# Optimization experiments

Measured on AMD Instinct MI355X. Metric: run time of the kernel, lower is better.

Reference implementation:

```python
"""Two-layer hybrid diffusion backbone over latent tokens with an un-noised context prefix.

Each layer is a single sandwich-normalised, adaLN-modulated mixer sub-layer whose mixing
width is split into two parallel head groups that read the same normalised input:
  group A: bidirectional Griffin RG-LRU (width-4 directional short conv + gated linear recurrence),
  group B: Conformer convolution module (GLU -> axial depthwise conv width 31 -> LayerNorm -> swish).
Each group is multiplied by its own SiLU gate path (Mamba-style widening); the groups are
concatenated and passed through one output projection.

Inputs:  x (BATCH, SEQ, D_MODEL), c (BATCH, D_MODEL), ctx (BATCH, CTX_LEN, D_MODEL), c_ctx (D_MODEL,)
         plus per-layer parameters stacked on a leading DEPTH axis.
Output:  latent stream (BATCH, SEQ, D_MODEL).
"""
import jax, jax.numpy as jnp
from jax import lax

D_MODEL = 1024
BATCH = 2
SEQ = 8192
DEPTH = 2

GRID_W = 64
CTX_LEN = 256
N_DIR = 2
LRU_WIDTH = 512
LRU_HEADS = 8
LRU_HEAD_DIM = LRU_WIDTH // LRU_HEADS
LRU_CONV = 4
LRU_C = 8.0
CONV_WIDTH = 512
CONV_K = 31
CONV_PAD = CONV_K // 2
MIX_WIDTH = LRU_WIDTH + CONV_WIDTH
IN_WIDTH = 2 * LRU_WIDTH + 3 * CONV_WIDTH
EPS = 1e-6


def rms_norm(x, g):
    xf = x.astype(jnp.float32)
    y = xf * lax.rsqrt(jnp.mean(xf * xf, axis=-1, keepdims=True) + EPS)
    return (y * g.astype(jnp.float32)).astype(x.dtype)


def layer_norm(x, g, b):
    xf = x.astype(jnp.float32)
    xc = xf - jnp.mean(xf, axis=-1, keepdims=True)
    var = jnp.mean(xc * xc, axis=-1, keepdims=True)
    return (xc * lax.rsqrt(var + EPS) * g.astype(jnp.float32) + b.astype(jnp.float32)).astype(x.dtype)


def depthwise_conv1d(u, taps, pad):
    return lax.conv_general_dilated(
        u, taps[:, None, :].astype(u.dtype), window_strides=(1,), padding=[pad],
        dimension_numbers=('NWC', 'WIO', 'NWC'), feature_group_count=u.shape[-1])


def rglru_coeffs(v, w_r, b_r, w_i, b_i, lam):
    bn, t, _ = v.shape
    vh = v.reshape(bn, t, LRU_HEADS, LRU_HEAD_DIM)
    r = jax.nn.sigmoid((jnp.einsum('bthi,hij->bthj', vh, w_r).reshape(bn, t, LRU_WIDTH) + b_r).astype(jnp.float32))
    i = jax.nn.sigmoid((jnp.einsum('bthi,hij->bthj', vh, w_i).reshape(bn, t, LRU_WIDTH) + b_i).astype(jnp.float32))
    log_a = -LRU_C * r * jax.nn.softplus(-lam.astype(jnp.float32))
    a = jnp.exp(log_a)
    b = jnp.sqrt(-jnp.expm1(2.0 * log_a)) * (i * v.astype(jnp.float32))
    return a, b


def linear_scan(a, b, h0, reverse):
    if reverse:
        a = jnp.flip(a, axis=1)
        b = jnp.flip(b, axis=1)

    def combine(left, right):
        return (left[0] * right[0], right[0] * left[1] + right[1])

    a_cum, h = lax.associative_scan(combine, (a, b), axis=1)
    h = h + a_cum * h0[:, None, :]
    h_last = h[:, -1]
    if reverse:
        h = jnp.flip(h, axis=1)
    return h, h_last


def rglru_branch(vc_in, vx_in, conv_w, conv_b, w_r, b_r, w_i, b_i, lam):
    out_c = jnp.zeros(vc_in.shape, jnp.float32)
    out_x = jnp.zeros(vx_in.shape, jnp.float32)
    for d in range(N_DIR):
        pad = (LRU_CONV - 1, 0) if d == 0 else (0, LRU_CONV - 1)
        vc = depthwise_conv1d(vc_in, conv_w[d], pad) + conv_b[d]
        ac, bc = rglru_coeffs(vc, w_r[d], b_r[d], w_i[d], b_i[d], lam[d])
        h0 = jnp.zeros((vc.shape[0], LRU_WIDTH), jnp.float32)
        hc, hc_last = linear_scan(ac, bc, h0, reverse=(d == 1))
        vx = depthwise_conv1d(vx_in, conv_w[d], pad) + conv_b[d]
        ax, bx = rglru_coeffs(vx, w_r[d], b_r[d], w_i[d], b_i[d], lam[d])
        hx, _ = linear_scan(ax, bx, hc_last, reverse=(d == 1))
        out_c = out_c + hc
        out_x = out_x + hx
    return out_c, out_x


def conformer_latent(val, glu, dw_w, dw_b, ln_g, ln_b, rows):
    v = val * jax.nn.sigmoid(glu)
    bn = v.shape[0]
    half = CONV_WIDTH // 2
    grid = v.reshape(bn, rows, GRID_W, CONV_WIDTH)
    taps_h = dw_w[:, :half][None, :, None, :].astype(v.dtype)
    taps_v = dw_w[:, half:][:, None, None, :].astype(v.dtype)
    yh = lax.conv_general_dilated(grid[..., :half], taps_h, (1, 1), [(0, 0), (CONV_PAD, CONV_PAD)],
                                  dimension_numbers=('NHWC', 'HWIO', 'NHWC'), feature_group_count=half)
    yv = lax.conv_general_dilated(grid[..., half:], taps_v, (1, 1), [(CONV_PAD, CONV_PAD), (0, 0)],
                                  dimension_numbers=('NHWC', 'HWIO', 'NHWC'), feature_group_count=half)
    y = jnp.concatenate([yh, yv], axis=-1).reshape(bn, rows * GRID_W, CONV_WIDTH) + dw_b
    return jax.nn.silu(layer_norm(y, ln_g, ln_b))


def conformer_context(val, glu, dw_w, dw_b, ln_g, ln_b):
    v = val * jax.nn.sigmoid(glu)
    y = depthwise_conv1d(v, dw_w, (CONV_PAD, CONV_PAD)) + dw_b
    return jax.nn.silu(layer_norm(y, ln_g, ln_b))


def hybrid_layer(x, xc, c_act, cctx_act, w_mod, b_mod, g_pre, g_post, w_in, conv_a_w, conv_a_b,
                 w_rgate, b_rgate, w_igate, b_igate, lru_lambda, dw_w, dw_b, ln_g, ln_b, w_out,
                 rows, update_ctx):
    mod_x = (c_act @ w_mod + b_mod)[:, None, :]
    mod_c = (cctx_act @ w_mod + b_mod)[None, None, :]
    shift_x, scale_x, gate_x = jnp.split(mod_x, 3, axis=-1)
    shift_c, scale_c, gate_c = jnp.split(mod_c, 3, axis=-1)

    hx = rms_norm(x, g_pre) * (1.0 + scale_x) + shift_x
    hc = rms_norm(xc, g_pre) * (1.0 + scale_c) + shift_c

    splits = [LRU_WIDTH, 2 * LRU_WIDTH, 2 * LRU_WIDTH + CONV_WIDTH, 2 * LRU_WIDTH + 2 * CONV_WIDTH]
    ux = hx @ w_in
    a_val_x, a_gate_x, b_val_x, b_glu_x, b_gate_x = jnp.split(ux, splits, axis=-1)
    if update_ctx:
        uc = hc @ w_in
        a_val_c, a_gate_c, b_val_c, b_glu_c, b_gate_c = jnp.split(uc, splits, axis=-1)
    else:
        a_val_c = hc @ w_in[:, :LRU_WIDTH]

    rec_c, rec_x = rglru_branch(a_val_c, a_val_x, conv_a_w, conv_a_b, w_rgate, b_rgate,
                                w_igate, b_igate, lru_lambda)
    conv_x = conformer_latent(b_val_x, b_glu_x, dw_w, dw_b, ln_g, ln_b, rows)

    mix_x = jnp.concatenate([rec_x.astype(x.dtype) * jax.nn.silu(a_gate_x),
                             conv_x * jax.nn.silu(b_gate_x)], axis=-1) @ w_out
    x = x + gate_x * rms_norm(mix_x, g_post)

    if update_ctx:
        conv_c = conformer_context(b_val_c, b_glu_c, dw_w, dw_b, ln_g, ln_b)
        mix_c = jnp.concatenate([rec_c.astype(xc.dtype) * jax.nn.silu(a_gate_c),
                                 conv_c * jax.nn.silu(b_gate_c)], axis=-1) @ w_out
        xc = xc + gate_c * rms_norm(mix_c, g_post)
    return x, xc


def setup_inputs(seed: int = 0) -> dict:
    key = jax.random.key(seed)
    ks = jax.random.split(key, 24)
    D = D_MODEL
    f32 = jnp.float32
    nrm = lambda k, shape, s: jax.random.normal(k, shape, f32) * s
    x = nrm(ks[0], (BATCH, SEQ, D), 1.0)
    c = nrm(ks[1], (BATCH, D), 1.0)
    ctx = nrm(ks[2], (BATCH, CTX_LEN, D), 1.0)
    c_ctx = nrm(ks[3], (D,), 1.0)
    w_mod = nrm(ks[4], (DEPTH, D, 3 * D), 0.5 * D ** -0.5)
    b_mod = nrm(ks[5], (DEPTH, 3 * D), 0.02)
    g_pre = 1.0 + nrm(ks[6], (DEPTH, D), 0.02)
    g_post = 1.0 + nrm(ks[7], (DEPTH, D), 0.02)
    w_in = nrm(ks[8], (DEPTH, D, IN_WIDTH), D ** -0.5)
    conv_a_w = nrm(ks[9], (DEPTH, N_DIR, LRU_CONV, LRU_WIDTH), LRU_CONV ** -0.5)
    conv_a_b = nrm(ks[10], (DEPTH, N_DIR, LRU_WIDTH), 0.02)
    w_rgate = nrm(ks[11], (DEPTH, N_DIR, LRU_HEADS, LRU_HEAD_DIM, LRU_HEAD_DIM), LRU_HEAD_DIM ** -0.5)
    b_rgate = nrm(ks[12], (DEPTH, N_DIR, LRU_WIDTH), 0.02)
    w_igate = nrm(ks[13], (DEPTH, N_DIR, LRU_HEADS, LRU_HEAD_DIM, LRU_HEAD_DIM), LRU_HEAD_DIM ** -0.5)
    b_igate = nrm(ks[14], (DEPTH, N_DIR, LRU_WIDTH), 0.02)
    u = jax.random.uniform(ks[15], (DEPTH, N_DIR, LRU_WIDTH), f32, 0.9, 0.999)
    a0 = u ** (1.0 / LRU_C)
    lru_lambda = jnp.log(a0) - jnp.log1p(-a0)
    dw_w = nrm(ks[16], (DEPTH, CONV_K, CONV_WIDTH), CONV_K ** -0.5)
    dw_b = nrm(ks[17], (DEPTH, CONV_WIDTH), 0.02)
    ln_g = 1.0 + nrm(ks[18], (DEPTH, CONV_WIDTH), 0.02)
    ln_b = nrm(ks[19], (DEPTH, CONV_WIDTH), 0.02)
    w_out = nrm(ks[20], (DEPTH, MIX_WIDTH, D), MIX_WIDTH ** -0.5)
    return {"x": x, "c": c, "ctx": ctx, "c_ctx": c_ctx, "w_mod": w_mod, "b_mod": b_mod,
            "g_pre": g_pre, "g_post": g_post, "w_in": w_in, "conv_a_w": conv_a_w,
            "conv_a_b": conv_a_b, "w_rgate": w_rgate, "b_rgate": b_rgate, "w_igate": w_igate,
            "b_igate": b_igate, "lru_lambda": lru_lambda, "dw_w": dw_w, "dw_b": dw_b,
            "ln_g": ln_g, "ln_b": ln_b, "w_out": w_out}


def reference(x, c, ctx, c_ctx, w_mod, b_mod, g_pre, g_post, w_in, conv_a_w, conv_a_b,
              w_rgate, b_rgate, w_igate, b_igate, lru_lambda, dw_w, dw_b, ln_g, ln_b, w_out):
    rows = x.shape[1] // GRID_W
    c_act = jax.nn.silu(c)
    cctx_act = jax.nn.silu(c_ctx)
    xc = ctx
    for l in range(DEPTH):
        x, xc = hybrid_layer(x, xc, c_act, cctx_act, w_mod[l], b_mod[l], g_pre[l], g_post[l], w_in[l],
                             conv_a_w[l], conv_a_b[l], w_rgate[l], b_rgate[l], w_igate[l], b_igate[l],
                             lru_lambda[l], dw_w[l], dw_b[l], ln_g[l], ln_b[l], w_out[l],
                             rows, update_ctx=(l < DEPTH - 1))
    return x
```

## Files before the change

kernel.hip:

```cpp
#include <hip/hip_runtime.h>
#include <hip/hip_cooperative_groups.h>
#include <cstdio>
#include <cstdint>
namespace cg = cooperative_groups;
#define MK_PER_PHASE 0
namespace pg8 {
#define PG8_LAS __attribute__((address_space(3)))
typedef unsigned short bf16_t;
typedef short bf16x8 __attribute__((ext_vector_type(8)));
typedef float f32x4 __attribute__((ext_vector_type(4)));
typedef unsigned u32x4 __attribute__((ext_vector_type(4)));
constexpr int BM = 256, BK = 64, HALF = 128, HTB = HALF * BK * 2  , STAGE_BYTES = 8 * HTB, NXCD = 8, WGM = 8;

__host__ __device__ __forceinline__ int lds_byte(int r, int c) { const int st = (r >> 4) * 2 + (c >> 5), rr = r & 15, cc = c & 31, ob = rr * 64 + cc * 2; return st * 1024 + (ob ^ (((ob >> 9) & 1) << 5)); }
__host__ __device__ __forceinline__ void stage_rc(int b, int& R, int& C) { const int st = b / 1024, sb = b % 1024, swz = sb ^ (((sb >> 9) & 1) << 5); R = (st >> 1) * 16 + swz / 64; C = (st & 1) * 32 + (swz % 64) / 2; }
__host__ __device__ __forceinline__ int perm32(int rho) { const int n = rho >> 4, i = rho & 15; return 8 * (i >> 2) + 4 * n + (i & 3); }

struct Unit { int pm, pn; };
struct Gemm { const bf16_t* A; const bf16_t* Bt; int M, N, K; };

struct StaticOrder {
    int nM, nN, nwg, G, c;
    __host__ __device__ void init(int M, int N, int G_, int c_) { nM = M / BM; nN = N / BM; nwg = nM * nN; G = G_; c = c_; }
    __host__ __device__ bool next(int i, Unit& u) const {
// ... 153 lines not shown
constexpr size_t WS_END = 255 * MiB;

constexpr int LDS_BYTES = 158720;
constexpr int MISC_OFF = 157696;

#define LAS __attribute__((address_space(3)))
typedef unsigned short bf16;
typedef unsigned v4u __attribute__((ext_vector_type(4)));
typedef unsigned v2u __attribute__((ext_vector_type(2)));
typedef float f32x4 __attribute__((ext_vector_type(4)));
typedef short bf16x8 __attribute__((ext_vector_type(8)));
typedef float f32x2v __attribute__((ext_vector_type(2)));
#define LDS_WAIT() asm volatile("s_waitcnt lgkmcnt(0)" ::: "memory")

__device__ __forceinline__ unsigned f2bf(float f) { unsigned u = __builtin_bit_cast(unsigned, f); return (u + 0x7fffu + ((u >> 16) & 1u)) >> 16; }
__device__ __forceinline__ unsigned pk2(float lo, float hi) { return f2bf(lo) | (f2bf(hi) << 16); }
__device__ __forceinline__ unsigned cvtpk(float lo, float hi) { unsigned r; asm volatile("v_cvt_pk_bf16_f32 %0, %1, %2" : "=v"(r) : "v"(lo), "v"(hi)); return r; }
__device__ __forceinline__ float bflo(unsigned u) { return __builtin_bit_cast(float, u << 16); }
__device__ __forceinline__ float bfhi(unsigned u) { return __builtin_bit_cast(float, u & 0xffff0000u); }
__device__ __forceinline__ float sigmoidf_(float x) { return 1.0f / (1.0f + __expf(-x)); }
__device__ __forceinline__ float siluf_(float x) { return x * __builtin_amdgcn_rcpf(1.0f + __builtin_amdgcn_exp2f(-1.44269504f * x)); }
__device__ __forceinline__ float wave_sum(float v) {
#pragma unroll
    for (int o = 1; o < 64; o <<= 1) v += __shfl_xor(v, o);
    return v;
}

struct Args {
    const float* in[21]; float* out; unsigned char* ws; int ph_lo, ph_hi, coop, pad;
};
enum { I_X = 0, I_C, I_CTX, I_CCTX, I_WMOD, I_BMOD, I_GPRE, I_GPOST, I_WIN, I_CAW, I_CAB, I_WR, I_BR, I_WI, I_BI, I_LAM, I_DWW, I_DWB, I_LNG, I_LNB, I_WOUT };

namespace pg8 {
struct EpiU {
    static constexpr bool PERM = true, AFTER_DRAIN = false;
    bf16_t* O;
    __device__ __forceinline__ void operator()(const f32x4 (&acc)[2][2][4][2], const Unit& u, int wr, int wc, int fr, int fq) const {
        const int row0 = u.pm * BM + wr * 64 + fr;
        if (u.pn >= 4 && u.pn < 8) {
            const int col0 = 1024 + 128 * (u.pn - 4) + wc * 32 + 8 * fq;
#pragma unroll
            for (int ai = 0; ai < 2; ++ai)
#pragma unroll
                for (int m = 0; m < 4; ++m) { f32x4 v0 = acc[ai][0][m][0], v1 = acc[ai][0][m][1]; const f32x4 g0 = acc[ai][1][m][0], g1 = acc[ai][1][m][1];
#pragma unroll
                    for (int e = 0; e < 4; ++e) { v0[e] = v0[e] * __builtin_amdgcn_rcpf(1.0f + __builtin_amdgcn_exp2f(-1.44269504f * g0[e])); v1[e] = v1[e] * __builtin_amdgcn_rcpf(1.0f + __builtin_amdgcn_exp2f(-1.44269504f * g1[e])); }
                    u32x4 w; w.x = cvt_pk_bf16(v0[0], v0[1]); w.y = cvt_pk_bf16(v0[2], v0[3]); w.z = cvt_pk_bf16(v1[0], v1[1]); w.w = cvt_pk_bf16(v1[2], v1[3]);
                    *(u32x4*)(O + (size_t)(row0 + ai * HALF + m * 16) * 2560 + col0) = w; }
            return;
        }
        const int col0 = u.pn * BM + wc * 32 + 8 * fq;
        const bool act = (u.pn == 2 || u.pn == 3 || u.pn >= 8);
#pragma unroll
        for (int ai = 0; ai < 2; ++ai)
#pragma unroll
            for (int m = 0; m < 4; ++m) { bf16_t* rowp = O + (size_t)(row0 + ai * HALF + m * 16) * 2560 + col0;
#pragma unroll
                for (int bj = 0; bj < 2; ++bj) { f32x4 v0 = acc[ai][bj][m][0], v1 = acc[ai][bj][m][1];
                    if (act) {
#pragma unroll
                        for (int e = 0; e < 4; ++e) { v0[e] = v0[e] * __builtin_amdgcn_rcpf(1.0f + __builtin_amdgcn_exp2f(-1.44269504f * v0[e])); v1[e] = v1[e] * __builtin_amdgcn_rcpf(1.0f + __builtin_amdgcn_exp2f(-1.44269504f * v1[e])); }
                    }
                    u32x4 w; w.x = cvt_pk_bf16(v0[0], v0[1]); w.y = cvt_pk_bf16(v0[2], v0[3]); w.z = cvt_pk_bf16(v1[0], v1[1]); w.w = cvt_pk_bf16(v1[2], v1[3]);
                    *(u32x4*)(rowp + bj * HALF) = w; } }
    }
};
struct EpiMix {
    static constexpr bool PERM = true, AFTER_DRAIN = false;
    bf16_t* O; float* ssq;
    __device__ __forceinline__ void operator()(const f32x4 (&acc)[2][2][4][2], const Unit& u, int wr, int wc, int fr, int fq) const {
        const int col0 = u.pn * BM + wc * 32 + 8 * fq;
#pragma unroll
        for (int ai = 0; ai < 2; ++ai)
#pragma unroll
            for (int m = 0; m < 4; ++m) { const int r = u.pm * BM + ai * HALF + wr * 64 + m * 16 + fr; bf16_t* rowp = O + (size_t)r * 1024 + col0; float s = 0.f;
#pragma unroll
                for (int bj = 0; bj < 2; ++bj) { const f32x4 v0 = acc[ai][bj][m][0], v1 = acc[ai][bj][m][1];
                    s += ((v0[0] * v0[0] + v0[1] * v0[1]) + (v0[2] * v0[2] + v0[3] * v0[3])) + ((v1[0] * v1[0] + v1[1] * v1[1]) + (v1[2] * v1[2] + v1[3] * v1[3]));
                    u32x4 w; w.x = cvt_pk_bf16(v0[0], v0[1]); w.y = cvt_pk_bf16(v0[2], v0[3]); w.z = cvt_pk_bf16(v1[0], v1[1]); w.w = cvt_pk_bf16(v1[2], v1[3]);
                    *(u32x4*)(rowp + bj * HALF) = w; }
                s += __shfl_xor(s, 16); s += __shfl_xor(s, 32);
                if (fq == 0) ssq[(size_t)r * 16 + u.pn * 4 + wc] = s; }
    }
};
}

__device__ __forceinline__ void p0_transpose_item(const float* W, int K, int N, bf16* WT, LAS float* scr, int item, int lane, bool glu_remap) {
    const int nblk = N / 32, kb = item / nblk, nb = item % nblk, k0 = 64 * kb, n0 = 32 * nb;
    int nd = n0;
    if (glu_remap) { if (n0 >= 1024 && n0 < 1536) nd = 1024 + 256 * ((n0 - 1024) >> 7) + ((n0 - 1024) & 127); else if (n0 >= 1536 && n0 < 2048) nd = 1024 + 256 * ((n0 - 1536) >> 7) + 128 + ((n0 - 1536) & 127); }
#pragma unroll 8
    for (int i = 0; i < 32; ++i) { const int kk = 2 * i + (lane >> 5); scr[kk * 33 + (lane & 31)] = W[(size_t)(k0 + kk) * N + n0 + (lane & 31)]; }
    LDS_WAIT(); asm volatile("" ::: "memory");
    const int c = lane & 7;
#pragma unroll
    for (int j = 0; j < 4; ++j) { const int n = (lane >> 3) + 8 * j; const LAS float* s = scr + (8 * c) * 33 + n;
        v4u o; o.x = pk2(s[0 * 33], s[1 * 33]); o.y = pk2(s[2 * 33], s[3 * 33]); o.z = pk2(s[4 * 33], s[5 * 33]); o.w = pk2(s[6 * 33], s[7 * 33]);
        *(v4u*)(WT + (size_t)(nd + n) * K + k0 + 8 * c) = o; }
    LDS_WAIT(); asm volatile("" ::: "memory");
}

__device__ __forceinline__ void p0_prologue(const Args& a, LAS unsigned char* lds, int tid, int lane, int wave) {
    const int G = gridDim.x, bx = blockIdx.x;
    unsigned char* ws = a.ws;
    {
        LAS float* part = (LAS float*)lds;
        float* MOD = (float*)(ws + WS_MOD);
        const float* c = a.in[I_C]; const float* cctx = a.in[I_CCTX];
        for (int un = bx; un < 192; un += G) {
            const int l = un / 96, n0 = (un % 96) * 32, cq = tid & 7, ks = tid >> 3;
            const float* wm = a.in[I_WMOD] + (size_t)l * 1024 * 3072 + n0 + cq * 4;
            f32x4 acc0 = {0.f, 0.f, 0.f, 0.f}, acc1 = acc0, acc2 = acc0;
#pragma unroll 4
            for (int kk = 0; kk < 16; ++kk) { const int k = ks * 16 + kk; const f32x4 w = *(const f32x4*)(wm + (size_t)k * 3072);
                const float a0 = siluf_(c[k]), a1 = siluf_(c[1024 + k]), a2 = siluf_(cctx[k]);
// ... 20 lines not shown
            for (int j = 0; j < 8; ++j) e[j] = W[(k0 + j) * 64 + col];
            v4u o; o.x = pk2(e[0], e[1]); o.y = pk2(e[2], e[3]); o.z = pk2(e[4], e[5]); o.w = pk2(e[6], e[7]);
            GWF[idx] = o;
        }
    }
    {
        LAS float* scr = (LAS float*)(lds + wave * 16384);
        const int gw = bx * NWAVES + wave, NGW = G * NWAVES;
        constexpr int I_1 = (1024 / 64) * (NIN / 32), I_2 = (1024 / 64) * (1024 / 32), NITEMS = 2 * (I_1 + I_2);
        bf16* BT1 = (bf16*)(ws + WS_BT1); bf16* BT2 = (bf16*)(ws + WS_BT2);
        for (int it = gw; it < NITEMS; it += NGW) {
            int r = it;
            if (r < I_1) { p0_transpose_item(a.in[I_WIN], 1024, NIN, BT1, scr, r, lane, true); continue; } r -= I_1;
            if (r < I_1) { p0_transpose_item(a.in[I_WIN] + (size_t)1024 * NIN, 1024, NIN, BT1 + (size_t)NIN * 1024, scr, r, lane, true); continue; } r -= I_1;
            if (r < I_2) { p0_transpose_item(a.in[I_WOUT], 1024, 1024, BT2, scr, r, lane, false); continue; } r -= I_2;
            p0_transpose_item(a.in[I_WOUT] + (size_t)1024 * 1024, 1024, 1024, BT2 + (size_t)1024 * 1024, scr, r, lane, false);
        }
    }
}

__device__ __forceinline__ void norm_phase(const Args& a, int mode, int lane, int wave) {
    unsigned char* ws = a.ws;
    const float* MOD = (const float*)(ws + WS_MOD); bf16* H = (bf16*)(ws + WS_H);
    const int gw = blockIdx.x * NWAVES + wave, NGW = gridDim.x * NWAVES;
    const int nrows = (mode == 2) ? MLAT : MROWS, ln = (mode == 0) ? 0 : 1;
    for (int row = gw; row < nrows; row += NGW) {
        const int vsel = row < MLAT ? (row >> 13) : 2;
        const float* src = row < MLAT ? a.in[I_X] + (size_t)row * 1024 : a.in[I_CTX] + (size_t)(row - MLAT) * 1024;
        f32x4 v[4];
#pragma unroll
        for (int j = 0; j < 4; ++j) v[j] = *((const f32x4*)src + lane + 64 * j);
#pragma unroll 1
        for (int lu = 0; lu < mode; ++lu) {
            const bf16* MIX = (const bf16*)(ws + WS_MIX) + (size_t)lu * MROWS * 1024; const float* SSQ = (const float*)(ws + (lu ? WS_SSQ1 : WS_SSQ));
            const float sp = lane < 16 ? SSQ[(size_t)row * 16 + lane] : 0.f;
            const float rstd = rsqrtf(wave_sum(sp) * (1.0f / 1024.0f) + EPSF);
            const float* gate = MOD + (lu * 3 + vsel) * 3072 + 2048; const float* gp = a.in[I_GPOST] + lu * 1024;
#pragma unroll
            for (int j = 0; j < 4; ++j) { const v2u mq = *((const v2u*)(MIX + (size_t)row * 1024) + lane + 64 * j); const f32x4 mx = {bflo(mq.x), bfhi(mq.x), bflo(mq.y), bfhi(mq.y)};
                const f32x4 gt = *((const f32x4*)gate + lane + 64 * j), gv = *((const f32x4*)gp + lane + 64 * j);
                v[j] += gt * (mx * rstd * gv); }
        }
        if (mode == 2) {
            float* dst = a.out + (size_t)row * 1024;
#pragma unroll
            for (int j = 0; j < 4; ++j) *((f32x4*)dst + lane + 64 * j) = v[j];
        } else {
            float s = 0.f;
#pragma unroll
            for (int j = 0; j < 4; ++j) s += (v[j].x * v[j].x + v[j].y * v[j].y) + (v[j].z * v[j].z + v[j].w * v[j].w);
            const float r = rsqrtf(wave_sum(s) * (1.0f / 1024.0f) + EPSF);
            const float* shift = MOD + (ln * 3 + vsel) * 3072; const float* scale = shift + 1024; const float* gpre = a.in[I_GPRE] + ln * 1024;
            v2u* o8 = (v2u*)(H + (size_t)row * 1024);
#pragma unroll
            for (int j = 0; j < 4; ++j) { const f32x4 sh = *((const f32x4*)shift + lane + 64 * j), sc = *((const f32x4*)scale + lane + 64 * j), gv = *((const f32x4*)gpre + lane + 64 * j);
                const f32x4 hv = v[j] * r * gv * (sc + 1.0f) + sh;
                v2u w; w.x = cvtpk(hv.x, hv.y); w.y = cvtpk(hv.z, hv.w); o8[lane + 64 * j] = w; }
        }
    }
}

__device__ __forceinline__ void conv16(const LAS unsigned* vt, const f32x2v (&w2)[31], const f32x2v b2, bf16* ybase, size_t ystride) {
#pragma unroll 1
    for (int tq = 0; tq < 4; ++tq) {
        const LAS unsigned* vq = vt + tq * 4 * 128;
        f32x2v acc[4];
#pragma unroll
        for (int t = 0; t < 4; ++t) acc[t] = b2;
#pragma unroll
        for (int rr = 0; rr < 34; ++rr) { const unsigned u = vq[rr * 128]; const f32x2v x = {bflo(u), bfhi(u)};
#pragma unroll
            for (int t = 0; t < 4; ++t) { const int k = rr - t; if (k >= 0 && k < 31) acc[t] += w2[k] * x; }
            if ((rr & 7) == 7) asm volatile("" ::: "memory"); }
#pragma unroll
        for (int t = 0; t < 4; ++t) *(unsigned*)(ybase + (size_t)(tq * 4 + t) * ystride) = cvtpk(acc[t].x, acc[t].y);
    }
}
__device__ __forceinline__ v4u glu8(const v4u vq, const v4u gq) {
    v4u o;
    o.x = pk2(bflo(vq.x) * sigmoidf_(bflo(gq.x)), bfhi(vq.x) * sigmoidf_(bfhi(gq.x)));
    o.y = pk2(bflo(vq.y) * sigmoidf_(bflo(gq.y)), bfhi(vq.y) * sigmoidf_(bfhi(gq.y)));
    o.z = pk2(bflo(vq.z) * sigmoidf_(bflo(gq.z)), bfhi(vq.z) * sigmoidf_(bfhi(gq.z)));
    o.w = pk2(bflo(vq.w) * sigmoidf_(bflo(gq.w)), bfhi(vq.w) * sigmoidf_(bfhi(gq.w)));
    return o;
}
__device__ __forceinline__ void conv_unit(const Args& a, LAS unsigned char* lds, int l, int grow0, int gstride, int vlo, int vhi, int coff, int cbase, int nrows, int ncall, int orow0, int ostride, int tid) {
    const bf16* U = (const bf16*)(a.ws + WS_U); bf16* Y = (bf16*)(a.ws + WS_Y);
    LAS unsigned* VT = (LAS unsigned*)lds;
    const int nchunk = nrows * 32;
#pragma unroll 1
    for (int i0 = tid; i0 < nchunk; i0 += 3 * NTHR) {
        v4u vq[3];
#pragma unroll
        for (int it = 0; it < 3; ++it) { const int i = i0 + it * NTHR, rr = i >> 5, ch = i & 31, row = grow0 + rr * gstride; const bool ok = i < nchunk && row >= vlo && row < vhi;
            vq[it] = *(const v4u*)(U + (size_t)(ok ? row : vlo) * NIN + coff + ch * 8); }
#pragma unroll
        for (int it = 0; it < 3; ++it) { const int i = i0 + it * NTHR, rr = i >> 5, ch = i & 31, row = grow0 + rr * gstride; const bool ok = row >= vlo && row < vhi;
            if (i < nchunk) { const v4u z = {0u, 0u, 0u, 0u}; *(LAS v4u*)(VT + rr * 128 + ch * 4) = ok ? vq[it] : z; } }
    }
    __syncthreads();
    int p = tid & 127; asm volatile("" : "+v"(p));
    const int tg = tid >> 7, c0 = cbase + 2 * p;
    f32x2v w2[31];
#pragma unroll
    for (int k = 0; k < 31; ++k) w2[k] = *(const f32x2v*)(a.in[I_DWW] + (size_t)(l * 31 + k) * 512 + c0);
    const f32x2v b2 = *(const f32x2v*)(a.in[I_DWB] + l * 512 + c0);
#pragma unroll 1
    for (int hc = 0; hc < ncall; ++hc) { const int tb = (tg * ncall + hc) * 16;
        conv16(VT + tb * 128 + p, w2, b2, Y + (size_t)(orow0 + tb * ostride) * 512 + c0, (size_t)ostride * 512); }
    __syncthreads();
}
__device__ __forceinline__ void ln_rows(const Args& a, int l, int nrows, int lane, int wave, int nblk) {
    const bf16* U = (const bf16*)(a.ws + WS_U); const bf16* Y = (const bf16*)(a.ws + WS_Y); bf16* MIXIN = (bf16*)(a.ws + WS_MIXIN);
    if ((int)blockIdx.x >= nblk) return;
    const int gw = blockIdx.x * NWAVES + wave, NGW = nblk * NWAVES, c0 = lane * 8;
    float lg[8], lb[8];
#pragma unroll
    for (int e = 0; e < 8; ++e) { lg[e] = a.in[I_LNG][l * 512 + c0 + e]; lb[e] = a.in[I_LNB][l * 512 + c0 + e]; }
    for (int row = gw; row < nrows; row += NGW) {
        const v4u yq = *(const v4u*)(Y + (size_t)row * 512 + c0); const v4u gq = *(const v4u*)(U + (size_t)row * NIN + 2048 + c0);
        float y[8] = {bflo(yq.x), bfhi(yq.x), bflo(yq.y), bfhi(yq.y), bflo(yq.z), bfhi(yq.z), bflo(yq.w), bfhi(yq.w)};
        const float gt[8] = {bflo(gq.x), bfhi(gq.x), bflo(gq.y), bfhi(gq.y), bflo(gq.z), bfhi(gq.z), bflo(gq.w), bfhi(gq.w)};
        float s = 0.f;
#pragma unroll
        for (int e = 0; e < 8; ++e) s += y[e];
        const float mean = wave_sum(s) * (1.0f / 512.0f); float q = 0.f;
#pragma unroll
        for (int e = 0; e < 8; ++e) { y[e] -= mean; q += y[e] * y[e]; }
        const float rstd = rsqrtf(wave_sum(q) * (1.0f / 512.0f) + EPSF);
        float o[8];
#pragma unroll
        for (int e = 0; e < 8; ++e) o[e] = siluf_(y[e] * rstd * lg[e] + lb[e]) * gt[e];
        v4u w; w.x = pk2(o[0], o[1]); w.y = pk2(o[2], o[3]); w.z = pk2(o[4], o[5]); w.w = pk2(o[6], o[7]);
        *(v4u*)(MIXIN + (size_t)row * 1024 + 512 + c0) = w;
    }
}

constexpr int RG_GW = 0, RG_FOLD = 32768, RG_F8 = 36864, RG_CAR = 40960, RG_WAVE = 57344, RG_WAVE_BYTES = 12544;
constexpr int NP16 = 4 * NPJ;
// ... 51 lines not shown
#pragma unroll
        for (int q = 0; q < 2; ++q)
#pragma unroll
            for (int jj = 0; jj < 4; ++jj) { float v0 = cbv.x, v1 = cbv.y;
#pragma unroll
                for (int k = 0; k < 4; ++k) { const unsigned u = Wd[q][jj + k]; v0 += cw[k].x * bflo(u); v1 += cw[k].y * bfhi(u); }
                *(LAS f32x2v*)(VCW + (4 * (2 * rh + q) + jj) * 68 + 2 * cp) = (f32x2v){v0, v1}; }
        bf16x8 af[2];
#pragma unroll
        for (int kk = 0; kk < 2; ++kk) { const LAS float* vp = VCW + fr * 68 + 32 * kk + 8 * fq; const f32x4 x0 = *(const LAS f32x4*)vp, x1 = *(const LAS f32x4*)(vp + 4);
            v4u pk; pk.x = cvtpk(x0.x, x0.y); pk.y = cvtpk(x0.z, x0.w); pk.z = cvtpk(x1.x, x1.y); pk.w = cvtpk(x1.z, x1.w); af[kk] = __builtin_bit_cast(bf16x8, pk); }
        float vcv[4][4];
#pragma unroll
        for (int ct = 0; ct < 4; ++ct)
#pragma unroll
            for (int jj = 0; jj < 4; ++jj) vcv[ct][jj] = VCW[(4 * fq + jj) * 68 + 16 * ct + fr];
        f32x4 accr[4], acci[4];
#pragma unroll
        for (int ct = 0; ct < 4; ++ct) { accr[ct] = (f32x4){0.f, 0.f, 0.f, 0.f}; acci[ct] = accr[ct];
#pragma unroll
            for (int kk = 0; kk < 2; ++kk) { const bf16x8 br = __builtin_bit_cast(bf16x8, GWLt[(ct * 2 + kk) * 64]), bi = __builtin_bit_cast(bf16x8, GWLt[(8 + ct * 2 + kk) * 64]);
                accr[ct] = __builtin_amdgcn_mfma_f32_16x16x32_bf16(af[kk], br, accr[ct], 0, 0, 0); acci[ct] = __builtin_amdgcn_mfma_f32_16x16x32_bf16(af[kk], bi, acci[ct], 0, 0, 0); } }
        float hsum[4][4];
#pragma unroll
        for (int ct = 0; ct < 4; ++ct) { float aa[4], bb[4];
            const float nbr = -1.44269504f * brv[ct], nbi = -1.44269504f * biv[ct];
#pragma unroll
            for (int p = 0; p < 2; ++p) {
                f32x2v xr = (f32x2v){accr[ct][2 * p], accr[ct][2 * p + 1]} * -1.44269504f + nbr, xi = (f32x2v){acci[ct][2 * p], acci[ct][2 * p + 1]} * -1.44269504f + nbi;
                xr = __builtin_elementwise_min(xr, (f32x2v){60.f, 60.f}); xi = __builtin_elementwise_min(xi, (f32x2v){60.f, 60.f});
                f32x2v d1, d2; d1.x = __builtin_amdgcn_exp2f(xr.x); d1.y = __builtin_amdgcn_exp2f(xr.y); d2.x = __builtin_amdgcn_exp2f(xi.x); d2.y = __builtin_amdgcn_exp2f(xi.y);
                d1 = d1 + 1.0f; d2 = d2 + 1.0f; const f32x2v m = d1 * d2; f32x2v inv; inv.x = __builtin_amdgcn_rcpf(m.x); inv.y = __builtin_amdgcn_rcpf(m.y);
                const f32x2v r = d2 * inv, ig = d1 * inv, la = r * sp8[ct], x2 = la + la, le = la * 1.44269504f;
                const f32x2v pom = -x2 * (x2 * (x2 * (x2 * (x2 * 0.0083333338f + 0.041666668f) + 0.16666667f) + 0.5f) + 1.0f);
                f32x2v av, om;
                if (FASTP) { av = la * (la * (la * (la * (la * 0.0083333338f + 0.041666668f) + 0.16666667f) + 0.5f) + 1.0f) + 1.0f; om = pom; }
                else { av.x = __builtin_amdgcn_exp2f(le.x); av.y = __builtin_amdgcn_exp2f(le.y);
                    const f32x2v o2 = 1.0f - av * av; om.x = x2.x > -0.25f ? pom.x : o2.x; om.y = x2.y > -0.25f ? pom.y : o2.y;
                    om = __builtin_elementwise_max(om, (f32x2v){0.f, 0.f}); }
                f32x2v sq; sq.x = __builtin_amdgcn_sqrtf(om.x); sq.y = __builtin_amdgcn_sqrtf(om.y);
                const f32x2v bv = sq * (ig * (f32x2v){vcv[ct][2 * p], vcv[ct][2 * p + 1]});
                aa[2 * p] = av.x; aa[2 * p + 1] = av.y; bb[2 * p] = bv.x; bb[2 * p + 1] = bv.y; }
            float hh = Hc[ct], A4 = 1.f;
#pragma unroll
            for (int jj = 0; jj < 4; ++jj) { hh = aa[jj] * hh + bb[jj]; A4 *= aa[jj]; hsum[ct][jj] = hh; }
            Hc[ct] = hh; if (!FINAL) Ac[ct] *= A4; }
        if (FINAL) {
            if (D == 1) {
#pragma unroll
                for (int ct = 0; ct < 4; ++ct)
#pragma unroll
                    for (int jp = 0; jp < 2; ++jp) HBW[(tile * 8 + ct * 2 + jp) * 64 + lane] = cvtpk(hsum[ct][2 * jp], hsum[ct][2 * jp + 1]);
            } else {
#pragma unroll
                for (int ct = 0; ct < 4; ++ct)
#pragma unroll
                    for (int jp = 0; jp < 2; ++jp) {
                        const unsigned hb = HBW[((3 - tile) * 8 + ct * 2 + (1 - jp)) * 64 + fr + 16 * (3 - fq)];
                        VCW[(4 * fq + 2 * jp) * 68 + 16 * ct + fr] = hsum[ct][2 * jp] + bfhi(hb); VCW[(4 * fq + 2 * jp + 1) * 68 + 16 * ct + fr] = hsum[ct][2 * jp + 1] + bflo(hb); }
                const size_t row = orow;
                const f32x4 s0 = *(const LAS f32x4*)(VCW + fr * 68 + 16 * fq), s1 = *(const LAS f32x4*)(VCW + fr * 68 + 16 * fq + 4), s2 = *(const LAS f32x4*)(VCW + fr * 68 + 16 * fq + 8), s3 = *(const LAS f32x4*)(VCW + fr * 68 + 16 * fq + 12);
                v4u o0, o1;
                o0.x = cvtpk(s0.x * bflo(g0.x), s0.y * bfhi(g0.x)); o0.y = cvtpk(s0.z * bflo(g0.y), s0.w * bfhi(g0.y)); o0.z = cvtpk(s1.x * bflo(g0.z), s1.y * bfhi(g0.z)); o0.w = cvtpk(s1.z * bflo(g0.w), s1.w * bfhi(g0.w));
                o1.x = cvtpk(s2.x * bflo(g1.x), s2.y * bfhi(g1.x)); o1.y = cvtpk(s2.z * bflo(g1.y), s2.w * bfhi(g1.y)); o1.z = cvtpk(s3.x * bflo(g1.z), s3.y * bfhi(g1.z)); o1.w = cvtpk(s3.z * bflo(g1.w), s3.w * bfhi(g1.w));
                bf16* op = MIXIN + row * 1024 + 64 * h + 16 * fq; *(v4u*)op = o0; *(v4u*)(op + 8) = o1;
            }
        }
    }
    if (!FINAL) {
#pragma unroll
// ... 96 lines not shown
    }
    nloc = mine > 0u ? mine : 1u; nx = cnt > 0u ? cnt : 1u;
}

__device__ __forceinline__ void xcd_barrier(const XcdBarrier& b) {
    asm volatile("s_waitcnt vmcnt(0)" ::: "memory");
    __syncthreads();
    if (threadIdx.x == 0) {
        unsigned* bar = b.bar;
        __builtin_amdgcn_s_waitcnt(0);
        unsigned nloc = b.st[0], nx = b.st[1];
        if (nloc == 0u) { xcd_barrier_complete(bar, b.x, nloc, nx); b.st[0] = nloc; b.st[1] = nx; }
        const unsigned old = xb_add(&bar[XB_XSUB(b.x)], 1u);
        const unsigned gen = old / nloc;
        if (old + 1u == (gen + 1u) * nloc) {
            __builtin_amdgcn_fence(__ATOMIC_RELEASE, "agent");
            asm volatile("s_waitcnt vmcnt(0)" ::: "memory");
            const unsigned og = xb_add(&bar[XB_TOP], 1u);
            const unsigned tg = og / nx;
            if (og + 1u == (tg + 1u) * nx) xb_add(&bar[XB_TOPGEN], 1u);
            else XB_SPIN(xb_ld(&bar[XB_TOPGEN]) == tg, bar);
            __builtin_amdgcn_fence(__ATOMIC_ACQUIRE, "agent");
            xb_add(&bar[XB_XGEN(b.x)], 1u);
            asm volatile("s_waitcnt vmcnt(0)" ::: "memory");
        } else {
            XB_SPIN(xb_ld(&bar[XB_XGEN(b.x)]) == gen, bar);
            __builtin_amdgcn_fence(__ATOMIC_ACQUIRE, "agent");
            asm volatile("s_waitcnt vmcnt(0)" ::: "memory");
        }
    }
    __syncthreads();
}

__device__ __forceinline__ void layer_phases(int l, const Args& args, LAS unsigned char* lds, const int tid0, const int lo, const int hi, const XcdBarrier& xbar) {
    const int G = gridDim.x; unsigned char* ws = args.ws;
    const int pb = 1 + 5 * l;
#define LAUNDER() int tid = tid0; asm volatile("" : "+v"(tid)); const int lane = tid & 63, wave = __builtin_amdgcn_readfirstlane(tid >> 6); int bx = blockIdx.x; asm volatile("" : "+s"(bx)); (void)lane; (void)wave; (void)bx
#define IN(k) (lo <= (k) && (k) < hi)
#define SEAM(k) do { if (IN(k) && IN((k) + 1)) { xcd_barrier(xbar); } } while (0)
        if (IN(pb)) { LAUNDER(); norm_phase(args, l, lane, wave); }
        SEAM(pb);
        if (IN(pb + 1)) { LAUNDER();
            pg8::Gemm g{(const pg8::bf16_t*)(ws + WS_H), (const pg8::bf16_t*)(ws + WS_BT1) + (size_t)l * NIN * 1024, MROWS, NIN, 1024};
            pg8::StaticOrder S; S.init(MROWS, NIN, G, bx);
            pg8::EpiU E{(pg8::bf16_t*)(ws + WS_U)};
            pg8::gemm_phase<pg8::EpiU, pg8::StaticOrder, true, true>(lds, g, S, E);
        }
        SEAM(pb + 1);
        if (IN(pb + 2)) { LAUNDER();
            const int nrun = (bx >= G - 16) ? 2 : 1;
#pragma unroll 1
            for (int k = 0; k < nrun; ++k) rg_run<false>(args, lds, l, k == 0 ? bx : 256 + (G - 1 - bx), tid, lane, wave);
            const int n_h = 256 + (l == 0 ? 16 : 0), n_conv = 128 + n_h;
            const int GC = G - 16;
            for (int un = bx; un < n_conv && bx < GC; un += GC) {
                int grow0, gstride, vlo, vhi, coff, cbase, nrows, ncall, orow0, ostride;
                if (un < 128) { const int bb = un >> 6, w = un & 63; vlo = bb * SEQ + w; vhi = vlo + SEQ; grow0 = vlo - 15 * 64; gstride = 64; coff = 1024 + 256; cbase = 256; nrows = 158; ncall = 2; orow0 = vlo; ostride = 64; }
                else { const int hu = un - 128; int r0, g;
                    if (hu < 256) { r0 = hu * 64; g = 0; vlo = r0; vhi = r0 + 64; }
                    else { const int cu = hu - 256, cc = cu >> 1, bb = cc >> 2; g = cu & 1; r0 = MLAT + cc * 64; vlo = MLAT + bb * CTXL; vhi = vlo + CTXL; }
                    grow0 = r0 - 15; gstride = 1; coff = 1024 + g * 256; cbase = g * 256; nrows = 94; ncall = 1; orow0 = r0; ostride = 1; }
                conv_unit(args, lds, l, grow0, gstride, vlo, vhi, coff, cbase, nrows, ncall, orow0, ostride, tid);
            }
        }
        SEAM(pb + 2);
        if (IN(pb + 3)) { LAUNDER();
            const int nrun = (l == 0 && bx >= G - 16) ? 2 : 1;
#pragma unroll 1
            for (int k = 0; k < nrun; ++k) rg_run<true>(args, lds, l, k == 0 ? bx : 256 + (G - 1 - bx), tid, lane, wave);
            ln_rows(args, l, (l == 0) ? MROWS : MLAT, lane, wave, (l == 0) ? G - 16 : G);
        }
        SEAM(pb + 3);
        if (IN(pb + 4)) { LAUNDER();
            const int M2 = (l == 0) ? MROWS : MLAT;
            pg8::Gemm g{(const pg8::bf16_t*)(ws + WS_MIXIN), (const pg8::bf16_t*)(ws + WS_BT2) + (size_t)l * 1024 * 1024, M2, 1024, 1024};
            pg8::StaticOrder S; S.init(M2, 1024, G, bx);
            pg8::EpiMix E{(pg8::bf16_t*)(ws + WS_MIX) + (size_t)l * MROWS * 1024, (float*)(ws + (l ? WS_SSQ1 : WS_SSQ))};
            pg8::gemm_phase<pg8::EpiMix, pg8::StaticOrder, true, true>(lds, g, S, E);
        }
        SEAM(pb + 4);
#undef IN
#undef SEAM
#undef LAUNDER
}

__global__ void __launch_bounds__(NTHR, 2) fwd_megakernel(Args args) {
    extern __shared__ __attribute__((aligned(16))) unsigned char lds_raw[];
    LAS unsigned char* lds = (LAS unsigned char*)lds_raw;
    const int tid = threadIdx.x, lane = tid & 63, wave = __builtin_amdgcn_readfirstlane(tid >> 6);
    const int G = gridDim.x, bx = blockIdx.x;
    unsigned char* ws = args.ws;
    const int lo = args.ph_lo, hi = args.ph_hi;
    if (args.coop == 2) cg::this_grid().sync();
    volatile LAS unsigned* MISC = (volatile LAS unsigned*)(lds + MISC_OFF);
    if (tid < 64) MISC[tid] = 0u;
    __syncthreads();
    XcdBarrier xbar; xbar.bar = (unsigned*)(ws + WS_CTL); xbar.x = 0; xbar.st = nullptr;
    if (args.coop == 1) xbar = xcd_barrier_post((unsigned*)(ws + WS_CTL), MISC + 8);
#define IN(k) (lo <= (k) && (k) < hi)
#define SEAM(k) do { if (IN(k) && IN((k) + 1)) { xcd_barrier(xbar); } } while (0)

    if (IN(0)) { p0_prologue(args, lds, tid, lane, wave); }
    SEAM(0);
#pragma unroll 1
    for (int l = 0; l < 2; ++l) { int lo_ = l; asm volatile("" : "+s"(lo_)); layer_phases(lo_, args, lds, tid, lo, hi, xbar); }
    if (IN(11)) { norm_phase(args, 2, lane, wave); }
#undef IN
#undef SEAM
}

// ... 30 lines not shown
```

Measured before the change: 721.6 us.

## Split ctx rows out of output GEMM, recompute RMS in norm phase, tweak conv/LRU

After: 712.0 us. No clear change (-1.3%).

```diff
diff --git a/kernel.hip b/kernel.hip
--- a/kernel.hip
+++ b/kernel.hip
@@ -209,6 +209,7 @@
 enum { I_X = 0, I_C, I_CTX, I_CCTX, I_WMOD, I_BMOD, I_GPRE, I_GPOST, I_WIN, I_CAW, I_CAB, I_WR, I_BR, I_WI, I_BI, I_LAM, I_DWW, I_DWB, I_LNG, I_LNB, I_WOUT };
 
 namespace pg8 {
+__device__ __forceinline__ void st16_wt(void* p, u32x4 w) { asm volatile("global_store_dwordx4 %0, %1, off sc1\n\ts_nop 1" :: "v"(p), "v"(w) : "memory"); }
 struct EpiU {
     static constexpr bool PERM = true, AFTER_DRAIN = false;
     bf16_t* O;
@@ -244,20 +245,19 @@
 };
 struct EpiMix {
     static constexpr bool PERM = true, AFTER_DRAIN = false;
-    bf16_t* O; float* ssq;
+    bf16_t* O; unsigned* cnt;
     __device__ __forceinline__ void operator()(const f32x4 (&acc)[2][2][4][2], const Unit& u, int wr, int wc, int fr, int fq) const {
         const int col0 = u.pn * BM + wc * 32 + 8 * fq;
 #pragma unroll
         for (int ai = 0; ai < 2; ++ai)
 #pragma unroll
-            for (int m = 0; m < 4; ++m) { const int r = u.pm * BM + ai * HALF + wr * 64 + m * 16 + fr; bf16_t* rowp = O + (size_t)r * 1024 + col0; float s = 0.f;
+            for (int m = 0; m < 4; ++m) { const int r = u.pm * BM + ai * HALF + wr * 64 + m * 16 + fr; bf16_t* rowp = O + (size_t)r * 1024 + col0;
 #pragma unroll
                 for (int bj = 0; bj < 2; ++bj) { const f32x4 v0 = acc[ai][bj][m][0], v1 = acc[ai][bj][m][1];
-                    s += ((v0[0] * v0[0] + v0[1] * v0[1]) + (v0[2] * v0[2] + v0[3] * v0[3])) + ((v1[0] * v1[0] + v1[1] * v1[1]) + (v1[2] * v1[2] + v1[3] * v1[3]));
                     u32x4 w; w.x = cvt_pk_bf16(v0[0], v0[1]); w.y = cvt_pk_bf16(v0[2], v0[3]); w.z = cvt_pk_bf16(v1[0], v1[1]); w.w = cvt_pk_bf16(v1[2], v1[3]);
-                    *(u32x4*)(rowp + bj * HALF) = w; }
-                s += __shfl_xor(s, 16); s += __shfl_xor(s, 32);
-                if (fq == 0) ssq[(size_t)r * 16 + u.pn * 4 + wc] = s; }
+                    if (cnt) st16_wt(rowp + bj * HALF, w); else *(u32x4*)(rowp + bj * HALF) = w; } }
+        if (cnt) { asm volatile("s_waitcnt vmcnt(0)" ::: "memory");
+            if (fr == 0 && fq == 0) __hip_atomic_fetch_add(cnt + 64 * u.pm, 1u, __ATOMIC_RELAXED, __HIP_MEMORY_SCOPE_AGENT); }
     }
 };
 }
@@ -344,14 +344,16 @@
         for (int j = 0; j < 4; ++j) v[j] = *((const f32x4*)src + lane + 64 * j);
 #pragma unroll 1
         for (int lu = 0; lu < mode; ++lu) {
-            const bf16* MIX = (const bf16*)(ws + WS_MIX) + (size_t)lu * MROWS * 1024; const float* SSQ = (const float*)(ws + (lu ? WS_SSQ1 : WS_SSQ));
-            const float sp = lane < 16 ? SSQ[(size_t)row * 16 + lane] : 0.f;
+            const bf16* MIX = (const bf16*)(ws + WS_MIX) + (size_t)lu * MROWS * 1024;
+            const float* gate = MOD + (lu * 3 + vsel) * 3072 + 2048; const float* gp = a.in[I_GPOST] + lu * 1024;
+            f32x4 mx[4]; float sp = 0.f;
+#pragma unroll
+            for (int j = 0; j < 4; ++j) { const v2u mq = *((const v2u*)(MIX + (size_t)row * 1024) + lane + 64 * j); mx[j] = (f32x4){bflo(mq.x), bfhi(mq.x), bflo(mq.y), bfhi(mq.y)};
+                sp += (mx[j].x * mx[j].x + mx[j].y * mx[j].y) + (mx[j].z * mx[j].z + mx[j].w * mx[j].w); }
             const float rstd = rsqrtf(wave_sum(sp) * (1.0f / 1024.0f) + EPSF);
-            const float* gate = MOD + (lu * 3 + vsel) * 3072 + 2048; const float* gp = a.in[I_GPOST] + lu * 1024;
-#pragma unroll
-            for (int j = 0; j < 4; ++j) { const v2u mq = *((const v2u*)(MIX + (size_t)row * 1024) + lane + 64 * j); const f32x4 mx = {bflo(mq.x), bfhi(mq.x), bflo(mq.y), bfhi(mq.y)};
-                const f32x4 gt = *((const f32x4*)gate + lane + 64 * j), gv = *((const f32x4*)gp + lane + 64 * j);
-                v[j] += gt * (mx * rstd * gv); }
+#pragma unroll
+            for (int j = 0; j < 4; ++j) { const f32x4 gt = *((const f32x4*)gate + lane + 64 * j), gv = *((const f32x4*)gp + lane + 64 * j);
+                v[j] += gt * (mx[j] * rstd * gv); }
         }
         if (mode == 2) {
             float* dst = a.out + (size_t)row * 1024;
@@ -399,24 +401,24 @@
 __device__ __forceinline__ void conv_unit(const Args& a, LAS unsigned char* lds, int l, int grow0, int gstride, int vlo, int vhi, int coff, int cbase, int nrows, int ncall, int orow0, int ostride, int tid) {
     const bf16* U = (const bf16*)(a.ws + WS_U); bf16* Y = (bf16*)(a.ws + WS_Y);
     LAS unsigned* VT = (LAS unsigned*)lds;
-    const int nchunk = nrows * 32;
-#pragma unroll 1
-    for (int i0 = tid; i0 < nchunk; i0 += 3 * NTHR) {
-        v4u vq[3];
-#pragma unroll
-        for (int it = 0; it < 3; ++it) { const int i = i0 + it * NTHR, rr = i >> 5, ch = i & 31, row = grow0 + rr * gstride; const bool ok = i < nchunk && row >= vlo && row < vhi;
-            vq[it] = *(const v4u*)(U + (size_t)(ok ? row : vlo) * NIN + coff + ch * 8); }
-#pragma unroll
-        for (int it = 0; it < 3; ++it) { const int i = i0 + it * NTHR, rr = i >> 5, ch = i & 31, row = grow0 + rr * gstride; const bool ok = row >= vlo && row < vhi;
-            if (i < nchunk) { const v4u z = {0u, 0u, 0u, 0u}; *(LAS v4u*)(VT + rr * 128 + ch * 4) = ok ? vq[it] : z; } }
-    }
-    __syncthreads();
     int p = tid & 127; asm volatile("" : "+v"(p));
     const int tg = tid >> 7, c0 = cbase + 2 * p;
     f32x2v w2[31];
 #pragma unroll
     for (int k = 0; k < 31; ++k) w2[k] = *(const f32x2v*)(a.in[I_DWW] + (size_t)(l * 31 + k) * 512 + c0);
     const f32x2v b2 = *(const f32x2v*)(a.in[I_DWB] + l * 512 + c0);
+    const int nchunk = nrows * 32;
+#pragma unroll 1
+    for (int i0 = tid; i0 < nchunk; i0 += 3 * NTHR) {
+        v4u vq[3];
+#pragma unroll
+        for (int it = 0; it < 3; ++it) { const int i = i0 + it * NTHR, rr = i >> 5, ch = i & 31, row = grow0 + rr * gstride; const bool ok = i < nchunk && row >= vlo && row < vhi;
+            vq[it] = *(const v4u*)(U + (size_t)(ok ? row : vlo) * NIN + coff + ch * 8); }
+#pragma unroll
+        for (int it = 0; it < 3; ++it) { const int i = i0 + it * NTHR, rr = i >> 5, ch = i & 31, row = grow0 + rr * gstride; const bool ok = row >= vlo && row < vhi;
+            if (i < nchunk) { const v4u z = {0u, 0u, 0u, 0u}; *(LAS v4u*)(VT + rr * 128 + ch * 4) = ok ? vq[it] : z; } }
+    }
+    __syncthreads();
 #pragma unroll 1
     for (int hc = 0; hc < ncall; ++hc) { const int tb = (tg * ncall + hc) * 16;
         conv16(VT + tb * 128 + p, w2, b2, Y + (size_t)(orow0 + tb * ostride) * 512 + c0, (size_t)ostride * 512); }
@@ -534,10 +536,11 @@
                 f32x2v d1, d2; d1.x = __builtin_amdgcn_exp2f(xr.x); d1.y = __builtin_amdgcn_exp2f(xr.y); d2.x = __builtin_amdgcn_exp2f(xi.x); d2.y = __builtin_amdgcn_exp2f(xi.y);
                 d1 = d1 + 1.0f; d2 = d2 + 1.0f; const f32x2v m = d1 * d2; f32x2v inv; inv.x = __builtin_amdgcn_rcpf(m.x); inv.y = __builtin_amdgcn_rcpf(m.y);
                 const f32x2v r = d2 * inv, ig = d1 * inv, la = r * sp8[ct], x2 = la + la, le = la * 1.44269504f;
-                const f32x2v pom = -x2 * (x2 * (x2 * (x2 * (x2 * 0.0083333338f + 0.041666668f) + 0.16666667f) + 0.5f) + 1.0f);
                 f32x2v av, om;
-                if (FASTP) { av = la * (la * (la * (la * (la * 0.0083333338f + 0.041666668f) + 0.16666667f) + 0.5f) + 1.0f) + 1.0f; om = pom; }
-                else { av.x = __builtin_amdgcn_exp2f(le.x); av.y = __builtin_amdgcn_exp2f(le.y);
+                if (FASTP) { const f32x2v q = la * (la * (la * (la * (la * 0.0083333338f + 0.041666668f) + 0.16666667f) + 0.5f) + 1.0f);
+                    av = q + 1.0f; om = -q * (q + 2.0f); }
+                else { const f32x2v pom = -x2 * (x2 * (x2 * (x2 * (x2 * 0.0083333338f + 0.041666668f) + 0.16666667f) + 0.5f) + 1.0f);
+                    av.x = __builtin_amdgcn_exp2f(le.x); av.y = __builtin_amdgcn_exp2f(le.y);
                     const f32x2v o2 = 1.0f - av * av; om.x = x2.x > -0.25f ? pom.x : o2.x; om.y = x2.y > -0.25f ? pom.y : o2.y;
                     om = __builtin_elementwise_max(om, (f32x2v){0.f, 0.f}); }
                 f32x2v sq; sq.x = __builtin_amdgcn_sqrtf(om.x); sq.y = __builtin_amdgcn_sqrtf(om.y);
@@ -700,6 +703,26 @@
     __syncthreads();
 }
 
+__device__ __forceinline__ void ctx_mix_tiles(const Args& a, int lane, int wave) {
+    const bf16* MIXIN = (const bf16*)(a.ws + WS_MIXIN); const bf16* BT2 = (const bf16*)(a.ws + WS_BT2); bf16* MIX = (bf16*)(a.ws + WS_MIX);
+    const int NGW = gridDim.x * NWAVES, fr = lane & 15, fq = lane >> 4;
+    for (int t = blockIdx.x * NWAVES + wave; t < 32 * 64; t += NGW) {
+        const int rg = t >> 6, cg = t & 63;
+        const bf16* ap = MIXIN + (size_t)(MLAT + 16 * rg + fr) * 1024 + 8 * fq;
+        const bf16* bp = BT2 + (size_t)(16 * cg + fr) * 1024 + 8 * fq;
+        f32x4 acc = {0.f, 0.f, 0.f, 0.f};
+#pragma unroll 1
+        for (int k0 = 0; k0 < 32; k0 += 8) { v4u av[8], bv[8];
+#pragma unroll
+            for (int i = 0; i < 8; ++i) { av[i] = *(const v4u*)(ap + 32 * (k0 + i)); bv[i] = *(const v4u*)(bp + 32 * (k0 + i)); }
+#pragma unroll
+            for (int i = 0; i < 8; ++i) acc = __builtin_amdgcn_mfma_f32_16x16x32_bf16(__builtin_bit_cast(bf16x8, av[i]), __builtin_bit_cast(bf16x8, bv[i]), acc, 0, 0, 0); }
+        bf16* op = MIX + (size_t)(MLAT + 16 * rg + 4 * fq) * 1024 + 16 * cg + fr;
+#pragma unroll
+        for (int j = 0; j < 4; ++j) op[(size_t)j * 1024] = (bf16)(cvtpk(acc[j], acc[j]) & 0xffffu);
+    }
+}
+
 __device__ __forceinline__ void layer_phases(int l, const Args& args, LAS unsigned char* lds, const int tid0, const int lo, const int hi, const XcdBarrier& xbar) {
     const int G = gridDim.x; unsigned char* ws = args.ws;
     const int pb = 1 + 5 * l;
@@ -740,10 +763,11 @@
         }
         SEAM(pb + 3);
         if (IN(pb + 4)) { LAUNDER();
-            const int M2 = (l == 0) ? MROWS : MLAT;
+            const int M2 = MLAT;
+            if (l == 0) ctx_mix_tiles(args, lane, wave);
             pg8::Gemm g{(const pg8::bf16_t*)(ws + WS_MIXIN), (const pg8::bf16_t*)(ws + WS_BT2) + (size_t)l * 1024 * 1024, M2, 1024, 1024};
             pg8::StaticOrder S; S.init(M2, 1024, G, bx);
-            pg8::EpiMix E{(pg8::bf16_t*)(ws + WS_MIX) + (size_t)l * MROWS * 1024, (float*)(ws + (l ? WS_SSQ1 : WS_SSQ))};
+            pg8::EpiMix E{(pg8::bf16_t*)(ws + WS_MIX) + (size_t)l * MROWS * 1024, nullptr};
             pg8::gemm_phase<pg8::EpiMix, pg8::StaticOrder, true, true>(lds, g, S, E);
         }
         SEAM(pb + 4);
```
